# Kernel tuning notes

Hardware: AMD Instinct MI355X
Metric: run time of the kernel (lower is better)

Reference implementation:

```python
import jax, jax.numpy as jnp
from jax import lax

D_MODEL = 1024
BATCH = 16
SEQ = 2048
DEPTH = 1
DEC_BATCH = 8
DEC_SEQ = 64
PAST_LEN = 2048

CHUNK = 64
QUERY_BLOCK = 128
MIX_WIDTH = D_MODEL
RET_HEADS = 4
RET_HEAD_DIM = MIX_WIDTH // 2 // RET_HEADS
RET_WIDTH = RET_HEADS * RET_HEAD_DIM
RET_ROPE_THETA = 10000.0
ATT_HEADS = 8
ATT_HEAD_DIM = (MIX_WIDTH - RET_WIDTH) // ATT_HEADS
ATT_WIDTH = ATT_HEADS * ATT_HEAD_DIM
ATT_KV_HEADS = 2
ATT_ROT_DIM = ATT_HEAD_DIM // 4
ATT_ROPE_THETA = 500000.0
IDX_HEADS = 8
IDX_DIM = 64
IDX_ROT_DIM = IDX_DIM // 4
MAX_TOPK = 256
NORM_EPS = 1e-6
SPLIT_SIZES = (RET_WIDTH, RET_WIDTH, RET_WIDTH, RET_WIDTH,
               ATT_WIDTH, ATT_KV_HEADS * ATT_HEAD_DIM, ATT_KV_HEADS * ATT_HEAD_DIM, ATT_WIDTH,
               IDX_HEADS * IDX_DIM, IDX_DIM, IDX_HEADS)
D_IN = sum(SPLIT_SIZES)
SPLIT_POINTS = tuple(sum(SPLIT_SIZES[:i + 1]) for i in range(len(SPLIT_SIZES) - 1))


def rmsnorm(x, g):
    xf = x.astype(jnp.float32)
    r = lax.rsqrt(jnp.mean(xf * xf, axis=-1, keepdims=True) + NORM_EPS)
    return (xf * r).astype(x.dtype) * g


def rope(x, pos, rot_dim, theta):
    half = rot_dim // 2
    inv = jnp.power(theta, -jnp.arange(half, dtype=jnp.float32) / half)
    ang = pos.astype(jnp.float32)[:, None] * inv[None, :]
    cos = jnp.cos(ang)[None, :, None, :].astype(x.dtype)
    sin = jnp.sin(ang)[None, :, None, :].astype(x.dtype)
    x1 = x[..., :half]
    x2 = x[..., half:rot_dim]
    return jnp.concatenate([x1 * cos - x2 * sin, x2 * cos + x1 * sin, x[..., rot_dim:]], axis=-1)


def retention(q, k, v, s0):
    b, t, h, dk = q.shape
    dv = v.shape[-1]
    c = min(t, CHUNK)
    nc = t // c
    log_gamma = jnp.log1p(-jnp.exp2(-5.0 - jnp.arange(h, dtype=jnp.float32)))
    n = jnp.arange(c, dtype=jnp.float32)
    intra = jnp.exp(log_gamma[:, None, None] * jnp.abs(n[:, None] - n[None, :])).astype(q.dtype)
    to_end = jnp.exp(log_gamma[None, :] * (c - 1.0 - n)[:, None]).astype(q.dtype)
    from_start = jnp.exp(log_gamma[None, :] * (n + 1.0)[:, None]).astype(q.dtype)
    chunk_decay = jnp.exp(log_gamma * c)
    qc = q.reshape(b, nc, c, h, dk)
    kc = k.reshape(b, nc, c, h, dk)
    vc = v.reshape(b, nc, c, h, dv)
    scores = jnp.einsum('bcnhd,bcmhd->bchnm', qc, kc) * intra
    out = jnp.einsum('bchnm,bcmhe->bcnhe', scores, vc)
    kv = jnp.einsum('bcmhd,bcmhe->cbhde', kc * to_end[:, :, None], vc).astype(jnp.float32)

    def step(s, kv_c):
        return s * chunk_decay[None, :, None, None] + kv_c, s

    s_final, s_prev = lax.scan(step, s0.astype(jnp.float32), kv)
    out = out + jnp.einsum('bcnhd,cbhde->bcnhe', qc * from_start[:, :, None], s_prev.astype(q.dtype))
    return out.reshape(b, t, h, dv), s_final.astype(q.dtype)


def dsa_attend(q, qi, wi, qpos, k, v, ki, kpos, topk):
    b, nq, _, hd = q.shape
    logits = jax.nn.relu(jnp.einsum('bqhd,bld->bqhl', qi, ki))
    index = jnp.einsum('bqhl,bqh->bql', logits, wi).astype(jnp.float32)
    admissible = (kpos // CHUNK)[None, :] <= (qpos // CHUNK)[:, None]
    index = jnp.where(admissible[None], index, -jnp.inf)
    top_val, sel = lax.top_k(index, topk)
    valid = jnp.isfinite(top_val)
    gather = jax.vmap(lambda rows, idx: rows[idx])
    kg = gather(k, sel)
    vg = gather(v, sel)
    qg = q.reshape(b, nq, ATT_KV_HEADS, ATT_HEADS // ATT_KV_HEADS, hd)
    s = jnp.einsum('bqkgd,bqnkd->bqkgn', qg, kg).astype(jnp.float32) * (hd ** -0.5)
    s = jnp.where(valid[:, :, None, None, :], s, -jnp.inf)
    p = jax.nn.softmax(s, axis=-1).astype(v.dtype)
    o = jnp.einsum('bqkgn,bqnkd->bqkgd', p, vg)
    return o.reshape(b, nq, ATT_WIDTH)


def mixer_layer(x, pos, ret_state, past_k, past_v, past_ki, norm_g, w_in, ret_gn_g, w_out):
    b, t, _ = x.shape
    h = rmsnorm(x, norm_g)
    proj = jnp.einsum('btd,de->bte', h, w_in)
    rq, rk, rv, rg, aq, ak, av, ag, iq, ik, iw = jnp.split(proj, SPLIT_POINTS, axis=-1)

    rq = rope(rq.reshape(b, t, RET_HEADS, RET_HEAD_DIM), pos, RET_HEAD_DIM, RET_ROPE_THETA)
    rk = rope(rk.reshape(b, t, RET_HEADS, RET_HEAD_DIM), pos, RET_HEAD_DIM, RET_ROPE_THETA) * (RET_HEAD_DIM ** -0.5)
    rv = rv.reshape(b, t, RET_HEADS, RET_HEAD_DIM)
    ro, new_ret = retention(rq, rk, rv, ret_state)
    ro = rmsnorm(ro, ret_gn_g.reshape(RET_HEADS, RET_HEAD_DIM)).reshape(b, t, RET_WIDTH) * jax.nn.silu(rg)

    aq = rope(aq.reshape(b, t, ATT_HEADS, ATT_HEAD_DIM), pos, ATT_ROT_DIM, ATT_ROPE_THETA)
    ak = rope(ak.reshape(b, t, ATT_KV_HEADS, ATT_HEAD_DIM), pos, ATT_ROT_DIM, ATT_ROPE_THETA)
    av = av.reshape(b, t, ATT_KV_HEADS, ATT_HEAD_DIM)
    iq = rope(iq.reshape(b, t, IDX_HEADS, IDX_DIM), pos, IDX_ROT_DIM, ATT_ROPE_THETA)
    ik = rope(ik.reshape(b, t, 1, IDX_DIM), pos, IDX_ROT_DIM, ATT_ROPE_THETA)[:, :, 0]
    iw = iw * (IDX_HEADS ** -0.5 * IDX_DIM ** -0.5)

    if past_k is None:
        n_keys = t
        topk = min(MAX_TOPK, n_keys // 4)
        nb = t // QUERY_BLOCK

        def blocks(a):
            return a.reshape((b, nb, QUERY_BLOCK) + a.shape[2:]).swapaxes(0, 1)

        def attend_block(args):
            qb, qib, wib, posb = args
            return dsa_attend(qb, qib, wib, posb, ak, av, ik, pos, topk)

        ao = lax.map(attend_block, (blocks(aq), blocks(iq), blocks(iw), pos.reshape(nb, QUERY_BLOCK)))
        ao = ao.swapaxes(0, 1).reshape(b, t, ATT_WIDTH)
    else:
        n_keys = past_k.shape[1] + t
        topk = min(MAX_TOPK, n_keys // 4)
        k_all = jnp.concatenate([past_k, ak], axis=1)
        v_all = jnp.concatenate([past_v, av], axis=1)
        ki_all = jnp.concatenate([past_ki, ik], axis=1)
        kpos = jnp.arange(n_keys, dtype=jnp.int32)
        ao = dsa_attend(aq, iq, iw, pos, k_all, v_all, ki_all, kpos, topk)
    ao = ao * jax.nn.silu(ag)

    mix = jnp.einsum('bte,ed->btd', jnp.concatenate([ro, ao], axis=-1), w_out)
    return x + mix, new_ret, ak, av, ik


def setup_inputs(seed: int = 0) -> dict:
    key = jax.random.key(seed)
    ks = jax.random.split(key, 11)
    f32 = jnp.float32
    return {
        'x_prompt': jax.random.normal(ks[0], (BATCH, SEQ, D_MODEL), f32),
        'x_sample': jax.random.normal(ks[1], (DEC_BATCH, DEC_SEQ, D_MODEL), f32),
        'state_ret': 0.05 * jax.random.normal(ks[2], (DEPTH, DEC_BATCH, RET_HEADS, RET_HEAD_DIM, RET_HEAD_DIM), f32),
        'cache_k': jax.random.normal(ks[3], (DEPTH, DEC_BATCH, PAST_LEN, ATT_KV_HEADS, ATT_HEAD_DIM), f32),
        'cache_v': jax.random.normal(ks[4], (DEPTH, DEC_BATCH, PAST_LEN, ATT_KV_HEADS, ATT_HEAD_DIM), f32),
        'cache_kidx': jax.random.normal(ks[5], (DEPTH, DEC_BATCH, PAST_LEN, IDX_DIM), f32),
        'norm_g': 1.0 + 0.05 * jax.random.normal(ks[6], (DEPTH, D_MODEL), f32),
        'w_in': jax.random.normal(ks[7], (DEPTH, D_MODEL, D_IN), f32) * (D_MODEL ** -0.5),
        'ret_gn_g': 1.0 + 0.05 * jax.random.normal(ks[8], (DEPTH, RET_WIDTH), f32),
        'w_out': jax.random.normal(ks[9], (DEPTH, MIX_WIDTH, D_MODEL), f32) * (MIX_WIDTH ** -0.5),
        'final_g': 1.0 + 0.05 * jax.random.normal(ks[10], (D_MODEL,), f32),
    }


def reference(x_prompt, x_sample, state_ret, cache_k, cache_v, cache_kidx, norm_g, w_in, ret_gn_g, w_out, final_g):
    pos_p = jnp.arange(x_prompt.shape[1], dtype=jnp.int32)
    pos_s = PAST_LEN + jnp.arange(x_sample.shape[1], dtype=jnp.int32)
    xp = x_prompt
    xs = x_sample
    ret_p, k_p, v_p, ki_p = [], [], [], []
    ret_s, k_s, v_s, ki_s = [], [], [], []
    for l in range(DEPTH):
        zero_state = jnp.zeros((xp.shape[0], RET_HEADS, RET_HEAD_DIM, RET_HEAD_DIM), xp.dtype)
        xp, sp, kp, vp, ip = mixer_layer(xp, pos_p, zero_state, None, None, None,
                                         norm_g[l], w_in[l], ret_gn_g[l], w_out[l])
        xs, ss, kss, vss, iss = mixer_layer(xs, pos_s, state_ret[l], cache_k[l], cache_v[l], cache_kidx[l],
                                            norm_g[l], w_in[l], ret_gn_g[l], w_out[l])
        ret_p.append(sp); k_p.append(kp); v_p.append(vp); ki_p.append(ip)
        ret_s.append(ss); k_s.append(kss); v_s.append(vss); ki_s.append(iss)
    y_prompt = rmsnorm(xp, final_g)
    y_sample = rmsnorm(xs, final_g)
    return (y_prompt, y_sample,
            jnp.stack(ret_p), jnp.stack(k_p), jnp.stack(v_p), jnp.stack(ki_p),
            jnp.stack(ret_s), jnp.stack(k_s), jnp.stack(v_s), jnp.stack(ki_s))
```

## Files before the change

kernel.hip:

```cpp
#include <hip/hip_runtime.h>
#include <hip/hip_cooperative_groups.h>
#include <stdint.h>
#include <cstdio>
namespace cg = cooperative_groups;

typedef __attribute__((ext_vector_type(8))) short bf16x8;
typedef __attribute__((ext_vector_type(4))) short s16x4;
typedef __attribute__((ext_vector_type(16))) float f32x16;
typedef __attribute__((ext_vector_type(4))) float f32x4;
typedef unsigned short u16;
typedef unsigned long long u64;


#define DI __device__ __forceinline__
#define MFMA32(a, b, c) __builtin_amdgcn_mfma_f32_32x32x16_bf16((a), (b), (c), 0, 0, 0)
#define MFMA16(a, b, c) __builtin_amdgcn_mfma_f32_16x16x32_bf16((a), (b), (c), 0, 0, 0)

#define NTOK 33280
#define NPROMPT 32768
#define LDS_BYTES 163840
#define HALF_LDS 81920
#define LAS __attribute__((address_space(3)))
#define KPITCH 2116

// ... 129 lines not shown
    }
  }
  __syncthreads();
}

DI void phase_prep(const Params& p, int tid) {
  const int gt = blockIdx.x * 512 + tid, GT = gridDim.x * 512;
  const int lane = tid & 63;
  for (int row0 = (gt >> 6) * 2; row0 < NTOK; row0 += (GT >> 6) * 2) {
    f32x4 v[2][4];
#pragma unroll
    for (int rr = 0; rr < 2; ++rr) {
      const float* sp = xrow(p, row0 + rr);
#pragma unroll
      for (int i = 0; i < 4; ++i) v[rr][i] = *(const f32x4*)(sp + i * 256 + lane * 4);
    }
#pragma unroll
    for (int rr = 0; rr < 2; ++rr) {
      float ss = 0.f;
#pragma unroll
      for (int i = 0; i < 4; ++i) ss += v[rr][i][0] * v[rr][i][0] + v[rr][i][1] * v[rr][i][1] + v[rr][i][2] * v[rr][i][2] + v[rr][i][3] * v[rr][i][3];
#pragma unroll
      for (int o = 32; o >= 1; o >>= 1) ss += __shfl_xor(ss, o);
#pragma unroll
      for (int i = 0; i < 4; ++i) *(s16x4*)(p.xb() + (size_t)(row0 + rr) * 1024 + i * 256 + lane * 4) = pack4(v[rr][i]);
      if (lane == 0) p.rinv()[row0 + rr] = rsqrtf(ss * (1.f / 1024.f) + 1e-6f);
    }
  }
  for (int i = gt; i < 4096 * 128; i += GT) {
    int n = i & 4095, kg = i >> 12;
    int sc = n;
    if (n < 1024) { const int P = n & 127; sc = (n & ~127) + 64 * ((P >> 4) & 1) + 16 * (P >> 5) + (P & 15); }
    float a[8];
    const float vmask = (n < 3912) ? 1.f : 0.f; const int scc = (sc < 3912) ? sc : 3911;
#pragma unroll
    for (int j = 0; j < 8; ++j) a[j] = p.w_in[(size_t)(kg * 8 + j) * 3912 + scc] * p.norm_g[kg * 8 + j] * vmask;
    *(bf16x8*)(p.WtIn() + (size_t)n * 1024 + kg * 8) = pack8(a[0], a[1], a[2], a[3], a[4], a[5], a[6], a[7]);
  }
  for (int i = gt; i < 1024 * 128; i += GT) {
    int n = i % 1024, kg = i / 1024;
    float a[8];
#pragma unroll
    for (int j = 0; j < 8; ++j) a[j] = p.w_out[(size_t)(kg * 8 + j) * 1024 + n];
    *(bf16x8*)(p.WtOut() + (size_t)n * 1024 + kg * 8) = pack8(a[0], a[1], a[2], a[3], a[4], a[5], a[6], a[7]);
  }
  for (int i = gt; i < 2112 * 64; i += GT) {
    int pos = i >> 6, k = i & 63;
    float inv = powf(10000.f, -(float)k / 64.f);
    float ang = (float)pos * inv;
    p.cosR()[i] = cosf(ang); p.sinR()[i] = sinf(ang);
  }
  for (int i = gt; i < 2112 * 8; i += GT) {
    int pos = i >> 3, k = i & 7;
    float inv = powf(500000.f, -(float)k / 8.f);
    float ang = (float)pos * inv;
    p.cosA()[i] = cosf(ang); p.sinA()[i] = sinf(ang);
  }
  for (int i = gt; i < 8 * 2048 * 2 * 8; i += GT) {
    int dg = i & 7, kvh = (i >> 3) & 1, t = (i >> 4) & 2047, b = i >> 15;
    const float* s = p.cache_k + ((size_t)(b * 2048 + t) * 2 + kvh) * 64 + dg * 8;
    *(bf16x8*)(p.kaS() + ((size_t)(b * 2 + kvh) * 2112 + t) * 64 + dg * 8) = pack8(s[0], s[1], s[2], s[3], s[4], s[5], s[6], s[7]);
  }
  for (int i = gt; i < 8 * 2 * 256 * 64; i += GT) {
    int d = i & 63, tg = (i >> 6) & 255, kvh = (i >> 14) & 1, b = i >> 15;
    float a[8];
#pragma unroll
    for (int j = 0; j < 8; ++j) a[j] = p.cache_v[((size_t)(b * 2048 + tg * 8 + j) * 2 + kvh) * 64 + d];
    *(bf16x8*)(p.vaTS() + ((size_t)(b * 2 + kvh) * 64 + d) * 2112 + tg * 8) = pack8(a[0], a[1], a[2], a[3], a[4], a[5], a[6], a[7]);
  }
  for (int i = gt; i < 8 * 2048 * 8; i += GT) {
    int dg = i & 7, t = (i >> 3) & 2047, b = i >> 14;
    const float* s = p.cache_kidx + (size_t)(b * 2048 + t) * 64 + dg * 8;
    *(bf16x8*)(p.kiS() + ((size_t)b * 2112 + t) * 64 + dg * 8) = pack8(s[0], s[1], s[2], s[3], s[4], s[5], s[6], s[7]);
  }
}

namespace pg8 {
constexpr int BM = 256, BK = 64, HALF = 128, HTB = HALF * BK * 2, STAGE_BYTES = 8 * HTB, NXCD = 8, WGM = 8;
DI int lds_byte(int r, int c) { const int st = (r >> 4) * 2 + (c >> 5), rr = r & 15, cc = c & 31, ob = rr * 64 + cc * 2; return st * 1024 + (ob ^ (((ob >> 9) & 1) << 5)); }
DI void stage_rc(int b, int& R, int& C) { const int st = b / 1024, sb = b % 1024, swz = sb ^ (((sb >> 9) & 1) << 5); R = (st >> 1) * 16 + swz / 64; C = (st & 1) * 32 + (swz % 64) / 2; }
struct Unit { int pm, pn; };
struct Gemm { const u16* A; const u16* Bt; int M, N, K; };
struct StaticOrder {
  int nM, nN, nwg, G, c; unsigned long long permtab;
  DI void init(int M, int N, int G_, int c_) { nM = M / BM; nN = N / BM; nwg = nM * nN; G = G_; c = c_; permtab = 0xFEDCBA9876543210ull; }
  DI bool next(int i, Unit& u) const {
    const long L = (long)i * G + c; if (L >= nwg) return false;
    int wgid = (int)L; { const int q = nwg / NXCD, r = nwg % NXCD, xcd = wgid % NXCD, off = wgid / NXCD; wgid = (xcd < r ? xcd * (q + 1) : r * (q + 1) + (xcd - r) * q) + off; }
    const int nig = WGM * nN, gid = wgid / nig, fm = gid * WGM, gsz = (nM - fm) < WGM ? (nM - fm) : WGM;
    u.pm = fm + ((wgid % nig) % gsz); u.pn = (int)((permtab >> (4 * ((wgid % nig) / gsz))) & 15ull); return true;
  }
};
template <class Epi>
DI void gemm_phase(LAS unsigned char* lds, const Gemm g, const StaticOrder& S, const Epi& E, int wave_id) {
  const int wid = wave_id; int lane = lane_id(); asm volatile("" : "+v"(lane)); const int tid = wid * 64 + lane;
  const int wr = wid >> 2, wc = wid & 3, fr = lane & 15, fq = lane >> 4;
  const int K = g.K, nt = K / BK;
  unsigned voffA[2], voffB[2];
#pragma unroll
  for (int i = 0; i < 2; ++i) { int R, C; stage_rc(tid * 16 + i * 8192, R, C); voffA[i] = (unsigned)(R * K + C) * 2u; voffB[i] = voffA[i]; }
  const size_t kstep = (size_t)(BK * 2);
  const size_t hstep = (size_t)HALF * K * 2;
  const size_t tstep = 2 * hstep;
  const unsigned ldsw = (unsigned)wid * 1024u;
  const int aoff = lds_byte(wr * 64 + fr, fq * 8), boff = lds_byte(wc * 32 + fr, fq * 8);
#define PG8_SA(b, h) (((b) * 2 + (h)) * HTB)
#define PG8_SB(b, h) ((4 + (b) * 2 + (h)) * HTB)
#define PG8_STAGE(bufoff, gbase, voff) do { _Pragma("unroll") for (int _i = 0; _i < 2; ++_i) \
    __builtin_amdgcn_global_load_lds((const unsigned*)((const char*)(gbase) + (voff)[_i]), (LAS unsigned*)(lds + (bufoff) + ldsw + _i * 8192), 16, 0, 0); } while (0)
#define PG8_LDA(dst, b, h) do { _Pragma("unroll") for (int m = 0; m < 4; ++m) _Pragma("unroll") for (int k = 0; k < 2; ++k) dst[m][k] = *(const LAS bf16x8*)(lds + PG8_SA(b, h) + aoff + m * 2048 + k * 1024); } while (0)
#define PG8_LDB(dst, b, h) do { _Pragma("unroll") for (int n = 0; n < 2; ++n) _Pragma("unroll") for (int k = 0; k < 2; ++k) dst[n][k] = *(const LAS bf16x8*)(lds + PG8_SB(b, h) + boff + n * 2048 + k * 1024); } while (0)
#define PG8_MMA(ai, bj, At, Bt) do { __builtin_amdgcn_s_setprio(1); _Pragma("unroll") for (int m = 0; m < 4; ++m) _Pragma("unroll") for (int n = 0; n < 2; ++n) _Pragma("unroll") for (int k = 0; k < 2; ++k) \
    acc[ai][bj][m][n] = __builtin_amdgcn_mfma_f32_16x16x32_bf16(Bt[n][k], At[m][k], acc[ai][bj][m][n], 0, 0, 0); __builtin_amdgcn_s_setprio(0); } while (0)
#define PG8_WAIT_V(n) asm volatile("s_waitcnt vmcnt(" #n ")" ::: "memory")
#define PG8_WAIT_L(n) asm volatile("s_waitcnt lgkmcnt(" #n ")" ::: "memory")
#define PG8_BAR __builtin_amdgcn_s_barrier()
#define PG8_SCHED __builtin_amdgcn_sched_barrier(0)
  Unit cur, nxt; int ui = 0;
  if (!S.next(0, cur)) return;
  f32x4 acc[2][2][4][2];
#pragma unroll
  for (int a = 0; a < 2; ++a)
#pragma unroll
    for (int b = 0; b < 2; ++b)
#pragma unroll
      for (int m = 0; m < 4; ++m)
#pragma unroll
        for (int n = 0; n < 2; ++n) acc[a][b][m][n] = (f32x4){0.f, 0.f, 0.f, 0.f};
  bf16x8 At[4][2], B0[2][2], B1[2][2];
  const char* cA = (const char*)g.A + (size_t)cur.pm * tstep; const char* cB = (const char*)g.Bt + (size_t)cur.pn * tstep;
  PG8_STAGE(PG8_SB(0, 0), cB, voffB); PG8_STAGE(PG8_SA(0, 0), cA, voffA); PG8_STAGE(PG8_SB(0, 1), cB + hstep, voffB); PG8_STAGE(PG8_SA(0, 1), cA + hstep, voffA);
  if (wr == 1) PG8_BAR;
  PG8_WAIT_V(4); PG8_BAR;
  PG8_STAGE(PG8_SB(1, 0), cB + kstep, voffB); PG8_STAGE(PG8_SA(1, 0), cA + kstep, voffA); PG8_STAGE(PG8_SB(1, 1), cB + hstep + kstep, voffB);
  PG8_WAIT_V(6); PG8_BAR;
  for (;;) {
    const bool has_next = S.next(ui + 1, nxt);
    const char* nA = has_next ? (const char*)g.A + (size_t)nxt.pm * tstep : cA; const char* nB = has_next ? (const char*)g.Bt + (size_t)nxt.pn * tstep : cB;
#ifndef REPK
#define REPK 1
#endif
    for (int rk = 0; rk < REPK; ++rk) {
    const char* nA2 = (rk == REPK - 1) ? nA : cA; const char* nB2 = (rk == REPK - 1) ? nB : cB;
    for (int t = 0; t < nt; t += 2) {
      const bool last = (t == nt - 2);
      const char* a1 = cA + (size_t)(t + 1) * kstep;
      const char* a2 = last ? nA2 : cA + (size_t)(t + 2) * kstep; const char* b2 = last ? nB2 : cB + (size_t)(t + 2) * kstep;
      const char* a3 = a2 + kstep; const char* b3 = b2 + kstep;
      PG8_LDB(B0, 0, 0); PG8_SCHED; PG8_LDA(At, 0, 0); PG8_STAGE(PG8_SA(1, 1), a1 + hstep, voffA);
      PG8_WAIT_L(8); PG8_BAR; PG8_WAIT_L(0); PG8_MMA(0, 0, At, B0); PG8_BAR; PG8_SCHED;
      PG8_LDB(B1, 0, 1); PG8_STAGE(PG8_SB(0, 0), b2, voffB);
      PG8_BAR; PG8_WAIT_L(0); PG8_MMA(0, 1, At, B1); PG8_BAR;
      PG8_LDA(At, 0, 1); PG8_STAGE(PG8_SA(0, 0), a2, voffA);
      PG8_BAR; PG8_WAIT_L(0); PG8_MMA(1, 0, At, B0); PG8_BAR; PG8_SCHED;
      PG8_STAGE(PG8_SB(0, 1), b2 + hstep, voffB);
      PG8_WAIT_V(6); PG8_BAR; PG8_MMA(1, 1, At, B1); PG8_BAR;
      PG8_LDB(B0, 1, 0); PG8_SCHED; PG8_LDA(At, 1, 0); PG8_STAGE(PG8_SA(0, 1), a2 + hstep, voffA);
      PG8_WAIT_L(8); PG8_BAR; PG8_WAIT_L(0); PG8_MMA(0, 0, At, B0); PG8_BAR; PG8_SCHED;
      PG8_LDB(B1, 1, 1); PG8_STAGE(PG8_SB(1, 0), b3, voffB);
      PG8_BAR; PG8_WAIT_L(0); PG8_MMA(0, 1, At, B1); PG8_BAR;
      PG8_LDA(At, 1, 1); PG8_STAGE(PG8_SA(1, 0), a3, voffA);
      PG8_BAR; PG8_WAIT_L(0); PG8_MMA(1, 0, At, B0); PG8_BAR; PG8_SCHED;
      PG8_STAGE(PG8_SB(1, 1), b3 + hstep, voffB);
      PG8_WAIT_V(6); PG8_BAR; PG8_MMA(1, 1, At, B1); PG8_BAR;
    }
    }
    {
      Unit eu = cur; int ewr = wr, ewc = wc; int el = lane_id();
      asm volatile("" : "+s"(eu.pm), "+s"(eu.pn), "+s"(ewr), "+s"(ewc), "+v"(el));
      int efr = el & 15, efq = el >> 4;
#ifndef REPEPI
#define REPEPI 1
#endif
      for (int re = 0; re < REPEPI; ++re) E(acc, eu, ewr, ewc, efr, efq, re);
    }
    if (!has_next) break;
#pragma unroll
    for (int a = 0; a < 2; ++a)
#pragma unroll
      for (int b = 0; b < 2; ++b)
#pragma unroll
        for (int m = 0; m < 4; ++m)
#pragma unroll
          for (int n = 0; n < 2; ++n) acc[a][b][m][n] = (f32x4){0.f, 0.f, 0.f, 0.f};
    cur = nxt; cA = nA; cB = nB; ++ui;
  }
  PG8_WAIT_V(0);
  if (wr == 0) PG8_BAR;
  PG8_BAR;
#undef PG8_SA
#undef PG8_SB
#undef PG8_STAGE
#undef PG8_LDA
#undef PG8_LDB
#undef PG8_MMA
#undef PG8_WAIT_V
#undef PG8_WAIT_L
#undef PG8_BAR
#undef PG8_SCHED
}
}


DI unsigned hx_w(int row, int c8) { return (unsigned)(row * 256 + ((c8 ^ ((row & 15) << 1)) << 3)); }
DI unsigned hx_r(int row, int c16) { return (unsigned)(row * 256 + ((c16 ^ (row & 15)) << 4)); }
#define EPI_BAR() asm volatile("s_waitcnt lgkmcnt(0)\n\ts_barrier" ::: "memory")


struct Epi1 {
  Params p; LAS unsigned char* hl0;
  DI void load_tabs(f32x4 (&tc)[4], f32x4 (&ts)[4], int tclass, int R0, bool samp, int wc, int fr, int fq) const {
    const float* cb = (tclass == 1) ? p.cosR() : p.cosA();
    const float* sb = (tclass == 1) ? p.sinR() : p.sinA();
    const int pitch = (tclass == 1) ? 64 : 8;
    const int coff = (tclass == 1) ? (16 * wc + 4 * fq) : (4 * (fq & 1));
#pragma unroll
    for (int m = 0; m < 4; ++m) {
      const int rowg = R0 + 16 * m + fr;
      const int pos = samp ? 2048 + ((rowg - NPROMPT) & 63) : (rowg & 2047);
      tc[m] = *(const f32x4*)(cb + pos * pitch + coff);
      ts[m] = *(const f32x4*)(sb + pos * pitch + coff);
    }
  }
  template <int AI, int BJ>
  DI void compute(f32x4 (&acc)[2][2][4][2], const f32x4 (&tc)[4], const f32x4 (&ts)[4], int blk, int wc, int fq) const {
    if (blk < 8) {
#pragma unroll
      for (int m = 0; m < 4; ++m) {
        const f32x4 v0 = acc[AI][BJ][m][0], v1 = acc[AI][BJ][m][1];
        f32x4 o0 = v0 * tc[m] - v1 * ts[m], o1 = v1 * tc[m] + v0 * ts[m];
        if (blk >= 4) { o0 *= 0.08838834764831845f; o1 *= 0.08838834764831845f; }
        acc[AI][BJ][m][0] = o0; acc[AI][BJ][m][1] = o1;
      }
    } else if ((blk >= 12 && blk < 16) || (blk >= 22 && blk < 26)) {
#pragma unroll
      for (int m = 0; m < 4; ++m)
#pragma unroll
        for (int n = 0; n < 2; ++n) {
          f32x4 v = acc[AI][BJ][m][n];
          v[0] = siluf(v[0]); v[1] = siluf(v[1]); v[2] = siluf(v[2]); v[3] = siluf(v[3]);
          acc[AI][BJ][m][n] = v;
        }
    } else if ((blk >= 8 && blk < 12) || blk == 21 || blk == 31) {
    } else {
      const bool ropew = ((wc & 1) == 0) && !(blk == 30 && wc >= 2);
      if (ropew) {
#pragma unroll
// ... 106 lines not shown
        *(bf16x8*)(tbp + (unsigned)f * fstr + ch * 8) = v;
      }
      EPI_BAR();
    }
  }
  DI void operator()(f32x4 (&acc)[2][2][4][2], const pg8::Unit& u, int wr, int wc, int fr, int fq, int re) const {
    const bool samp = (u.pm * 256 >= NPROMPT);
    const int tclass = (u.pn < 4) ? 1 : ((u.pn == 8 || u.pn == 9 || u.pn == 10 || u.pn >= 13) ? 2 : 0);
    const int blk0 = u.pn * 2, blk1 = u.pn * 2 + 1;
    float rvv[2][4];
#pragma unroll
    for (int ai = 0; ai < 2; ++ai)
#pragma unroll
      for (int m = 0; m < 4; ++m) rvv[ai][m] = (1.f / REPK) * p.rinv()[u.pm * 256 + ai * 128 + wr * 64 + 16 * m + fr];
    f32x4 tc[4], ts[4];
    load_tabs(tc, ts, tclass, u.pm * 256 + wr * 64, samp, wc, fr, fq);
#pragma unroll
    for (int ai = 0; ai < 2; ++ai)
#pragma unroll
      for (int m = 0; m < 4; ++m)
#pragma unroll
        for (int bj = 0; bj < 2; ++bj)
#pragma unroll
          for (int n = 0; n < 2; ++n) acc[ai][bj][m][n] *= rvv[ai][m];
    compute<0, 0>(acc, tc, ts, blk0, wc, fq);
    compute<0, 1>(acc, tc, ts, blk1, wc, fq);
    load_tabs(tc, ts, tclass, u.pm * 256 + 128 + wr * 64, samp, wc, fr, fq);
    compute<1, 0>(acc, tc, ts, blk0, wc, fq);
    compute<1, 1>(acc, tc, ts, blk1, wc, fq);
    emit<0, 0>(acc, u, blk0, samp, wr, wc, fr, fq);
    emit<0, 1>(acc, u, blk1, samp, wr, wc, fr, fq);
    emit<1, 0>(acc, u, blk0, samp, wr, wc, fr, fq);
    emit<1, 1>(acc, u, blk1, samp, wr, wc, fr, fq);
  }
};

struct Epi2 {
  Params p; unsigned char* hl;
  DI void operator()(f32x4 (&acc)[2][2][4][2], const pg8::Unit& u, int wr, int wc, int fr, int fq, int re) const {
    u16* z = p.gate();
    const int lane = fr + 16 * fq;
#pragma unroll
    for (int ai = 0; ai < 2; ++ai)
#pragma unroll
      for (int bj = 0; bj < 2; ++bj) {
#pragma unroll
        for (int m = 0; m < 4; ++m)
#pragma unroll
          for (int n = 0; n < 2; ++n)
            *(s16x4*)(hl + hx_w(16 * m + fr, 8 * wc + 4 * n + fq)) = pack4(acc[ai][bj][m][n] * (1.f / REPK));
        EPI_BAR();
        const unsigned R0 = u.pm * 256 + ai * 128 + wr * 64;
        const unsigned cb = u.pn * 256 + bj * 128;
#pragma unroll
        for (int i = 0; i < 4; ++i) {
          const int row = 16 * wc + 4 * i + (lane >> 4), c16 = lane & 15;
          const bf16x8 v = *(const bf16x8*)(hl + hx_r(row, c16));
          *(bf16x8*)(z + (R0 + row) * 1024u + cb + c16 * 8) = v;
        }
        EPI_BAR();
      }
  }
};

DI void ret_kv_item(const Params& p, int item, int tid) {
  const int lane = tid & 63, w = tid >> 6, r = lane & 31, hh = lane >> 5;
  const u16 *kT, *vT; int T, c;
  if (item < 2048) { const int bh = item >> 5; c = item & 31; T = 2048; kT = p.krT() + (size_t)bh * 128 * 2048; vT = p.vrT() + (size_t)bh * 128 * 2048; }
  else { const int bh = item - 2048; c = 0; T = 64; kT = p.krT() + (size_t)64 * 128 * 2048 + (size_t)bh * 128 * 64; vT = p.vrT() + (size_t)64 * 128 * 2048 + (size_t)bh * 128 * 64; }
  const int e0 = (w & 1) * 64, d0 = (w >> 1) * 64;
  f32x16 acc[2][2];
  acc[0][0] = zero16(); acc[0][1] = zero16(); acc[1][0] = zero16(); acc[1][1] = zero16();
#pragma unroll
  for (int ks = 0; ks < 4; ++ks) {
    bf16x8 a0 = ldg8(vT + (size_t)(e0 + r) * T + c * 64 + ks * 16 + hh * 8);
    bf16x8 a1 = ldg8(vT + (size_t)(e0 + 32 + r) * T + c * 64 + ks * 16 + hh * 8);
    bf16x8 b0 = ldg8(kT + (size_t)(d0 + r) * T + c * 64 + ks * 16 + hh * 8);
    bf16x8 b1 = ldg8(kT + (size_t)(d0 + 32 + r) * T + c * 64 + ks * 16 + hh * 8);
    acc[0][0] = MFMA32(a0, b0, acc[0][0]);
    acc[0][1] = MFMA32(a0, b1, acc[0][1]);
    acc[1][0] = MFMA32(a1, b0, acc[1][0]);
    acc[1][1] = MFMA32(a1, b1, acc[1][1]);
  }
  float* o = p.kvT() + (size_t)item * 16384;
#pragma unroll
  for (int a = 0; a < 2; ++a)
#pragma unroll
    for (int b = 0; b < 2; ++b)
#pragma unroll
      for (int i = 0; i < 16; ++i)
        o[(e0 + a * 32 + crow(i, hh)) * 128 + d0 + b * 32 + r] = acc[a][b][i];
}

template <int NS>
DI void select_query(const u16* krow, int nj, int lane, u64* dst) {
  unsigned key[NS];
#pragma unroll
  for (int j = 0; j < NS; ++j) { const unsigned k = krow[j * 64 + lane]; key[j] = (j < nj) ? k : 0u; }
  constexpr int NP = (NS + 1) / 2;
  unsigned pk[NP];
#pragma unroll
  for (int i = 0; i < NP; ++i) pk[i] = key[2 * i] | ((2 * i + 1 < NS ? key[2 * i + 1] : 0u) << 16);
  unsigned prefix = 0;
  int cntp = 0;
  const unsigned ones = 0x00010001u;
  for (int bit = 15; bit >= 0; --bit) {
    const unsigned cand = prefix | (1u << bit);
    const unsigned c1 = cand - 1u;
    const unsigned cv = c1 | (c1 << 16);
    unsigned acc0 = 0, acc1 = 0;
#pragma unroll
    for (int i = 0; i < NP; ++i) {
      unsigned d, m;
      asm("v_pk_sub_u16 %0, %1, %2 clamp" : "=v"(d) : "v"(pk[i]), "v"(cv));
      asm("v_pk_min_u16 %0, %1, %2" : "=v"(m) : "v"(d), "v"(ones));
      if (i & 1) acc1 += m; else acc0 += m;
    }
    const unsigned a = acc0 + acc1;
    const int cnt = wave_sum((int)((a & 0xffffu) + (a >> 16)));
    if (cnt >= 256) { prefix = cand; cntp = cnt; }
    if (cnt == 256) break;
  }
  int wlo = 0, whi = 0;
  if (cntp == 256) {
#pragma unroll
    for (int j = 0; j < NS; ++j) {
      const u64 sm = __ballot(key[j] >= prefix);
      if (lane == j) { wlo = (int)(unsigned)sm; whi = (int)(unsigned)(sm >> 32); }
    }
  } else {
    int cgt = 0;
#pragma unroll
    for (int j = 0; j < NS; ++j) cgt += (key[j] > prefix) ? 1 : 0;
    cgt = wave_sum(cgt);
    const int rneed = 256 - cgt;
    int running = 0;
    const u64 lt = (1ull << lane) - 1ull;
#pragma unroll
    for (int j = 0; j < NS; ++j) {
      const bool eq = key[j] == prefix;
      const u64 em = __ballot(eq);
      const int rank = running + __popcll(em & lt);
      const bool sel = (key[j] > prefix) || (eq && rank < rneed);
      const u64 sm = __ballot(sel);
      if (lane == j) { wlo = (int)(unsigned)sm; whi = (int)(unsigned)(sm >> 32); }
      running += __popcll(em);
    }
  }
  if (lane < nj) dst[lane] = ((u64)(unsigned)whi << 32) | (u64)(unsigned)wlo;
}

DI void idx_item(const Params& p, unsigned char* lds, int tid, bool samp, int b, int grp) {
  const int lane = tid & 63, w = tid >> 6;
  const int t0 = grp * 16;
  int L, g0; const u16* ki;
  if (!samp) { const int c = t0 >> 6; L = (c + 1) * 64; g0 = b * 2048 + t0; ki = p.kiP() + (size_t)b * 2048 * 64; }
  else { L = 2112; g0 = NPROMPT + b * 64 + t0; ki = p.kiS() + (size_t)b * 2112 * 64; }
  const int nj = L >> 6;
  if (L <= 256) {
    for (int qq = 0; qq < 4; ++qq) {
      const int q = w * 4 + qq;
      if (lane < nj) p.maskbits()[(size_t)(g0 + q) * 33 + lane] = ~0ull;
    }
    return;
  }
  u16* keys = (u16*)lds;
#ifndef REPMF
#define REPMF 1
#endif
#ifndef REPSEL
#define REPSEL 1
#endif
#ifndef REPKV
#define REPKV 1
#endif
  for (int rmf = 0; rmf < REPMF; ++rmf) {
    const int qn = lane & 15, quad = lane >> 4;
    bf16x8 qf[8][2];
    float wv[8];
#pragma unroll
    for (int h = 0; h < 8; ++h) {
      qf[h][0] = ldg8(p.qi() + (size_t)(g0 + qn) * 512 + h * 64 + quad * 8);
      qf[h][1] = ldg8(p.qi() + (size_t)(g0 + qn) * 512 + h * 64 + 32 + quad * 8);
      wv[h] = p.wi()[(size_t)(g0 + qn) * 8 + h];
    }
    bf16x8 A0[4], A1[4], N0[4], N1[4];
#pragma unroll
    for (int i = 0; i < 4; ++i) {
      const int kt = w + 4 * i;
      A0[i] = ldg8(ki + (size_t)(kt * 16 + qn) * 64 + quad * 8);
      A1[i] = ldg8(ki + (size_t)(kt * 16 + qn) * 64 + 32 + quad * 8);
    }
    for (int base = 0; base < nj; base += 4) {
#pragma unroll
      for (int i = 0; i < 4; ++i) {
        const int t = min(base + 4 + i, nj - 1);
        const int kt = w + 4 * t;
        N0[i] = ldg8(ki + (size_t)(kt * 16 + qn) * 64 + quad * 8);
        N1[i] = ldg8(ki + (size_t)(kt * 16 + qn) * 64 + 32 + quad * 8);
      }
#pragma unroll
      for (int i = 0; i < 4; ++i) {
        const int t = base + i;
        if (t < nj) {
          const int kt = w + 4 * t;
          float idx[4] = {0.f, 0.f, 0.f, 0.f};
#pragma unroll
          for (int h = 0; h < 8; ++h) {
            f32x4 acc = {0.f, 0.f, 0.f, 0.f};
            acc = MFMA16(A0[i], qf[h][0], acc);
            acc = MFMA16(A1[i], qf[h][1], acc);
#pragma unroll
            for (int e = 0; e < 4; ++e) idx[e] += fmaxf(acc[e], 0.f) * wv[h];
          }
          s16x4 kv;
#pragma unroll
          for (int e = 0; e < 4; ++e) {
            _Float16 hv = (_Float16)idx[e];
            u16 bits = __builtin_bit_cast(u16, hv);
            kv[e] = (short)((bits & 0x8000) ? (u16)~bits : (u16)(bits | 0x8000));
          }
          *(s16x4*)(keys + qn * KPITCH + kt * 16 + quad * 4) = kv;
        }
      }
#pragma unroll
      for (int i = 0; i < 4; ++i) { A0[i] = N0[i]; A1[i] = N1[i]; }
    }
  }
  __syncthreads();
  for (int qq = 0; qq < 4 * REPSEL; ++qq) {
    const int q = w * 4 + (qq & 3);
    const u16* krow = keys + q * KPITCH;
    u64* dst = p.maskbits() + (size_t)(g0 + q) * 33;
    if (nj <= 8) select_query<8>(krow, nj, lane, dst);
    else if (nj <= 16) select_query<16>(krow, nj, lane, dst);
    else if (nj <= 24) select_query<24>(krow, nj, lane, dst);
    else select_query<33>(krow, nj, lane, dst);
  }
  __syncthreads();
}

DI void scan_item(const Params& p, int item, int tid) {
  if (item < 1024) {
    const int bh = item >> 4, slab = item & 15;
    const int idx = slab * 1024 + tid * 4;
    const int h = bh & 3;
    const float cd = exp2f(64.f * log2gamma(h));
    f32x4 s = {0.f, 0.f, 0.f, 0.f};
    for (int c0 = 0; c0 < 32; c0 += 8) {
      f32x4 kvb[8];
#pragma unroll
      for (int i = 0; i < 8; ++i) kvb[i] = *(const f32x4*)(p.kvT() + (size_t)(bh * 32 + c0 + i) * 16384 + idx);
#pragma unroll
      for (int i = 0; i < 8; ++i) {
        *(s16x4*)(p.sprevT() + (size_t)(bh * 32 + c0 + i) * 16384 + idx) = pack4(s);
        s = s * cd + kvb[i];
      }
    }
    const int e = idx >> 7, d = idx & 127;
    float* o = p.out + OUT_STP + (size_t)bh * 16384;
#pragma unroll
    for (int j = 0; j < 4; ++j) o[(d + j) * 128 + e] = s[j];
  } else {
    const int it = item - 1024;
    const int bh = it >> 4, slab = it & 15;
    const int idx = slab * 1024 + tid * 4;
    const int h = bh & 3;
    const float cd = exp2f(64.f * log2gamma(h));
    const int e = idx >> 7, d = idx & 127;
    const float* s0 = p.state_ret + (size_t)bh * 16384;
    f32x4 s;
#pragma unroll
    for (int j = 0; j < 4; ++j) s[j] = s0[(d + j) * 128 + e];
    const size_t base = (size_t)(2048 + bh) * 16384 + idx;
    s16x4 o = pack4(s);
    *(s16x4*)(p.sprevT() + base) = o;
    f32x4 kv = *(const f32x4*)(p.kvT() + base);
    s = s * cd + kv;
    float* oo = p.out + OUT_STS + (size_t)bh * 16384;
#pragma unroll
    for (int j = 0; j < 4; ++j) oo[(d + j) * 128 + e] = s[j];
  }
}

DI void attn_item(const Params& p, unsigned char* lds, int tid, bool samp, int b, int c, int kvh, int qh) {
  const int lane = tid & 63, w = tid >> 6, r = lane & 31, hh = lane >> 5;
  const int T = samp ? 2112 : 2048;
  const int nkt = samp ? 33 : c + 1;
  const int g0 = (samp ? NPROMPT + b * 64 : b * 2048 + c * 64) + qh * 32;
  const u16* K = samp ? p.kaS() + (size_t)(b * 2 + kvh) * 2112 * 64 : p.kaP() + (size_t)(b * 2 + kvh) * 2048 * 64;
  const u16* VT = samp ? p.vaTS() + (size_t)(b * 2 + kvh) * 64 * 2112 : p.vaTP() + (size_t)(b * 2 + kvh) * 64 * 2048;
  const int head = kvh * 4 + w;
  u16* Ks = (u16*)lds;
  u16* Vs = Ks + 64 * 72;
  u64* mL = (u64*)(lds + 2 * 9216);
  {
    u64 mv[5];
#pragma unroll
    for (int i = 0; i < 5; ++i) { const int ix = tid + 256 * i; mv[i] = p.maskbits()[(size_t)g0 * 33 + (ix < 32 * 33 ? ix : 32 * 33 - 1)]; }
#pragma unroll
    for (int i = 0; i < 5; ++i) { const int ix = tid + 256 * i; if (ix < 32 * 33) mL[ix] = mv[i]; }
  }
  bf16x8 qf[4];
#pragma unroll
  for (int ks = 0; ks < 4; ++ks) qf[ks] = ldg8(p.qa() + (size_t)(g0 + r) * 512 + head * 64 + ks * 16 + hh * 8);
  f32x16 O[2];
  O[0] = zero16(); O[1] = zero16();
  float mrun = -1e30f, lrun = 0.f;
  const int lrow = tid >> 3, lch = tid & 7;
  bf16x8 pk0, pk1, pv0, pv1, nk0, nk1, nv0, nv1;
  pk0 = ldg8(K + (size_t)(lrow)*64 + lch * 8);
  pk1 = ldg8(K + (size_t)(lrow + 32) * 64 + lch * 8);
  pv0 = ldg8(VT + (size_t)(lrow)*T + lch * 8);
  pv1 = ldg8(VT + (size_t)(lrow + 32) * T + lch * 8);
  nk0 = pk0; nk1 = pk1; nv0 = pv0; nv1 = pv1;
  if (nkt > 1) {
    nk0 = ldg8(K + (size_t)(64 + lrow) * 64 + lch * 8);
    nk1 = ldg8(K + (size_t)(64 + lrow + 32) * 64 + lch * 8);
    nv0 = ldg8(VT + (size_t)(lrow)*T + 64 + lch * 8);
    nv1 = ldg8(VT + (size_t)(lrow + 32) * T + 64 + lch * 8);
  }
  for (int kt = 0; kt < nkt; ++kt) {
    __syncthreads();
    *(bf16x8*)(Ks + lrow * 72 + lch * 8) = pk0;
    *(bf16x8*)(Ks + (lrow + 32) * 72 + lch * 8) = pk1;
    *(bf16x8*)(Vs + lrow * 72 + lch * 8) = pv0;
    *(bf16x8*)(Vs + (lrow + 32) * 72 + lch * 8) = pv1;
    __syncthreads();
    pk0 = nk0; pk1 = nk1; pv0 = nv0; pv1 = nv1;
    if (kt + 2 < nkt) {
      nk0 = ldg8(K + (size_t)((kt + 2) * 64 + lrow) * 64 + lch * 8);
      nk1 = ldg8(K + (size_t)((kt + 2) * 64 + lrow + 32) * 64 + lch * 8);
      nv0 = ldg8(VT + (size_t)(lrow)*T + (kt + 2) * 64 + lch * 8);
      nv1 = ldg8(VT + (size_t)(lrow + 32) * T + (kt + 2) * 64 + lch * 8);
    }
    f32x16 S[2];
#pragma unroll
    for (int st = 0; st < 2; ++st) {
      S[st] = zero16();
#pragma unroll
      for (int ks = 0; ks < 4; ++ks) {
        bf16x8 kf = *(const bf16x8*)(Ks + (st * 32 + r) * 72 + ks * 16 + hh * 8);
        S[st] = MFMA32(kf, qf[ks], S[st]);
      }
    }
    const u64 W = mL[r * 33 + kt];
    const int wl = (int)(((unsigned)W) >> (4 * hh)), wh = (int)(((unsigned)(W >> 32)) >> (4 * hh));
    float mx = fmaxf(S[0][0], S[1][0]);
#pragma unroll
    for (int i = 1; i < 16; ++i) mx = fmaxf(mx, fmaxf(S[0][i], S[1][i]));
    mx = fmaxf(mx, __shfl_xor(mx, 32));
    const float mn = fmaxf(mrun, mx);
    const float alpha = __builtin_amdgcn_exp2f(mrun - mn);
    const bool resc = __any(mn != mrun);
    mrun = mn;
    float ls = 0.f;
#pragma unroll
    for (int st = 0; st < 2; ++st)
#pragma unroll
      for (int i = 0; i < 16; ++i) {
        const int keep = __builtin_amdgcn_sbfe(st ? wh : wl, (i & 3) + 8 * (i >> 2), 1);
        const float pvv = __int_as_float(__float_as_int(__builtin_amdgcn_exp2f(S[st][i] - mn)) & keep);
        S[st][i] = pvv;
        ls += pvv;
      }
    lrun = lrun * alpha + ls;
    if (resc) {
#pragma unroll
      for (int dt = 0; dt < 2; ++dt)
#pragma unroll
        for (int i = 0; i < 16; ++i) O[dt][i] *= alpha;
    }
#pragma unroll
    for (int st = 0; st < 2; ++st)
#pragma unroll
      for (int s2 = 0; s2 < 2; ++s2) {
        bf16x8 pf = pack8(S[st][8 * s2 + 0], S[st][8 * s2 + 1], S[st][8 * s2 + 2], S[st][8 * s2 + 3],
                          S[st][8 * s2 + 4], S[st][8 * s2 + 5], S[st][8 * s2 + 6], S[st][8 * s2 + 7]);
#pragma unroll
        for (int dt = 0; dt < 2; ++dt) {
          s16x4 lo = *(const s16x4*)(Vs + (dt * 32 + r) * 72 + st * 32 + 16 * s2 + 4 * hh);
          s16x4 hi = *(const s16x4*)(Vs + (dt * 32 + r) * 72 + st * 32 + 16 * s2 + 8 + 4 * hh);
          bf16x8 vf = __builtin_shufflevector(lo, hi, 0, 1, 2, 3, 4, 5, 6, 7);
          O[dt] = MFMA32(vf, pf, O[dt]);
        }
      }
  }
  {
    float lt = lrun + __shfl_xor(lrun, 32);
    const float inv = 1.f / lt;
    const u16* grow = p.gate() + (size_t)(g0 + r) * 1024 + 512 + head * 64;
    u16* mrow = p.mix() + (size_t)(g0 + r) * 1024 + 512 + head * 64;
    s16x4 gvv[2][4];
#pragma unroll
    for (int dt = 0; dt < 2; ++dt)
#pragma unroll
      for (int q4 = 0; q4 < 4; ++q4) gvv[dt][q4] = *(const s16x4*)(grow + dt * 32 + 8 * q4 + 4 * hh);
#pragma unroll
    for (int dt = 0; dt < 2; ++dt)
#pragma unroll
      for (int q4 = 0; q4 < 4; ++q4) {
        const int d = dt * 32 + 8 * q4 + 4 * hh;
        f32x4 of;
#pragma unroll
        for (int j = 0; j < 4; ++j) {
          const float gf = __uint_as_float(((unsigned)(u16)gvv[dt][q4][j]) << 16);
          of[j] = O[dt][q4 * 4 + j] * inv * gf;
        }
        *(s16x4*)(mrow + d) = pack4(of);
      }
  }
  __syncthreads();
}

DI void ret_out_item(const Params& p, unsigned char* lds, int item, int tid) {
  const int lane = tid & 63, w = tid >> 6, r = lane & 31, hh = lane >> 5;
  int bh, c, T, g0; const u16* vT;
  if (item < 2048) { bh = item >> 5; c = item & 31; T = 2048; g0 = (bh >> 2) * 2048 + c * 64; vT = p.vrT() + (size_t)bh * 128 * 2048; }
  else { bh = item - 2048; c = 0; T = 64; g0 = NPROMPT + (bh >> 2) * 64; vT = p.vrT() + (size_t)64 * 128 * 2048 + (size_t)bh * 128 * 64; }
  const int h = bh & 3;
  const float l2g = log2gamma(h);
  const int nt = w & 1, eh = w >> 1;
  const int n = nt * 32 + r;
  bf16x8 qf[8], kf[8];
#pragma unroll
  for (int ks = 0; ks < 8; ++ks) qf[ks] = ldg8(p.qr() + (size_t)(g0 + n) * 512 + h * 128 + ks * 16 + hh * 8);
#pragma unroll
  for (int ks = 0; ks < 8; ++ks) kf[ks] = ldg8(p.kr() + (size_t)(g0 + r) * 512 + h * 128 + ks * 16 + hh * 8);
  __builtin_amdgcn_sched_barrier(0);
  bf16x8 pf[2][2];
#pragma unroll
  for (int mt = 0; mt < 2; ++mt) {
    f32x16 S = zero16();
#pragma unroll
    for (int ks = 0; ks < 8; ++ks) S = MFMA32(kf[ks], qf[ks], S);
    if (mt == 0) {
#pragma unroll
      for (int ks = 0; ks < 8; ++ks) kf[ks] = ldg8(p.kr() + (size_t)(g0 + 32 + r) * 512 + h * 128 + ks * 16 + hh * 8);
      __builtin_amdgcn_sched_barrier(0);
    }
#pragma unroll
    for (int i = 0; i < 16; ++i) {
      const int m = mt * 32 + crow(i, hh);
      const int dd = n > m ? n - m : m - n;
      S[i] *= exp2f((float)dd * l2g);
    }
    pf[mt][0] = pack8(S[0], S[1], S[2], S[3], S[4], S[5], S[6], S[7]);
    pf[mt][1] = pack8(S[8], S[9], S[10], S[11], S[12], S[13], S[14], S[15]);
  }
  const float fs = exp2f((float)(n + 1) * l2g);
  const u16* sp = p.sprevT() + (size_t)item * 16384;
  f32x16 tot[2];
  float ss = 0.f;
  s16x4 vlo[2][2][2], vhi[2][2][2];
#pragma unroll
  for (int et = 0; et < 2; ++et)
#pragma unroll
    for (int mt = 0; mt < 2; ++mt)
#pragma unroll
      for (int s2 = 0; s2 < 2; ++s2) {
        const u16* vp = vT + (size_t)((2 * eh + et) * 32 + r) * T + c * 64 + mt * 32 + 16 * s2 + 4 * hh;
        vlo[et][mt][s2] = ldg4(vp); vhi[et][mt][s2] = ldg4(vp + 8);
      }
  __builtin_amdgcn_sched_barrier(0);
#pragma unroll
  for (int et = 0; et < 2; ++et) {
    const int e = (2 * eh + et) * 32 + r;
    bf16x8 sf[8];
#pragma unroll
    for (int ks = 0; ks < 8; ++ks) sf[ks] = ldg8(sp + (size_t)e * 128 + ks * 16 + hh * 8);
    __builtin_amdgcn_sched_barrier(0);
    f32x16 Oi = zero16(), X = zero16();
#pragma unroll
// ... 30 lines not shown
#pragma unroll
  for (int et = 0; et < 2; ++et)
#pragma unroll
    for (int q4 = 0; q4 < 4; ++q4) {
      const int e = (2 * eh + et) * 32 + 8 * q4 + 4 * hh;
      f32x4 of;
#pragma unroll
      for (int j = 0; j < 4; ++j) {
        const float gf = __uint_as_float(((unsigned)(u16)gvv[et][q4][j]) << 16);
        of[j] = tot[et][q4 * 4 + j] * rinv * ggv[et][q4][j] * gf;
      }
      *(s16x4*)(mrow + e) = pack4(of);
    }
}

DI void phase_final(const Params& p, int tid) {
  const int gt = blockIdx.x * 512 + tid, GT = gridDim.x * 512;
  const int lane = tid & 63;
  for (int row0 = (gt >> 6) * 2; row0 < NTOK; row0 += (GT >> 6) * 2) {
    f32x4 v[2][4];
    s16x4 zz[2][4];
#pragma unroll
    for (int rr = 0; rr < 2; ++rr) {
      const float* xr = xrow(p, row0 + rr);
      const u16* zr = p.gate() + (size_t)(row0 + rr) * 1024;
#pragma unroll
      for (int i = 0; i < 4; ++i) { v[rr][i] = *(const f32x4*)(xr + i * 256 + lane * 4); zz[rr][i] = *(const s16x4*)(zr + i * 256 + lane * 4); }
    }
    f32x4 g[4];
#pragma unroll
    for (int i = 0; i < 4; ++i) g[i] = *(const f32x4*)(p.final_g + i * 256 + lane * 4);
#pragma unroll
    for (int rr = 0; rr < 2; ++rr) {
      float ss = 0.f;
#pragma unroll
      for (int i = 0; i < 4; ++i) {
#pragma unroll
        for (int j = 0; j < 4; ++j) v[rr][i][j] += __uint_as_float(((unsigned)(u16)zz[rr][i][j]) << 16);
        ss += v[rr][i][0] * v[rr][i][0] + v[rr][i][1] * v[rr][i][1] + v[rr][i][2] * v[rr][i][2] + v[rr][i][3] * v[rr][i][3];
      }
#pragma unroll
      for (int o = 32; o >= 1; o >>= 1) ss += __shfl_xor(ss, o);
      const float rv = rsqrtf(ss * (1.f / 1024.f) + 1e-6f);
      float* y = p.out + OUT_Y + (size_t)(row0 + rr) * 1024;
#pragma unroll
      for (int i = 0; i < 4; ++i) *(f32x4*)(y + i * 256 + lane * 4) = v[rr][i] * rv * g[i];
    }
  }
}

#ifndef REP0
#define REP0 1
#endif
#ifndef REP1
#define REP1 1
#endif
#ifndef REP2
#define REP2 1
#endif
#ifndef REP3
#define REP3 1
#endif
#ifndef REP4
#define REP4 1
#endif
#ifndef REP5
#define REP5 1
#endif
__global__ void __launch_bounds__(512, 2) fwd_megakernel(Params p) {
  __shared__ __attribute__((aligned(16))) unsigned char lds[LDS_BYTES];
  cg::grid_group grid = cg::this_grid();
  const int wave_id = __builtin_amdgcn_readfirstlane((int)threadIdx.x >> 6);
#define FRESH_TID() int tid = wave_id * 64 + lane_id(); asm volatile("" : "+v"(tid)); const int half = tid >> 8, htid = tid & 255; unsigned char* ldsh = lds + half * HALF_LDS; (void)htid; (void)ldsh;
  if (p.out == nullptr) grid.sync();
  if (wave_id == 0 && lane_id() == 0) (void)xb_add(&p.bar()[XB_XCNT(xb_xcc_id())], 1u);
  for (int rep = 0; rep < REP0; ++rep) {
  { FRESH_TID(); phase_prep(p, tid); }
  xcd_barrier(p.bar(), wave_id);
  }
  for (int rep = 0; rep < REP1; ++rep) {
  {
    FRESH_TID();
    pg8::Gemm g; g.A = p.xb(); g.Bt = p.WtIn(); g.M = NTOK; g.N = 4096; g.K = 1024;
    pg8::StaticOrder S; S.init(g.M, g.N, (int)gridDim.x, (int)blockIdx.x); S.permtab = 0xEFBCD87694105A32ull;
    Epi1 E; E.p = p; E.hl0 = (LAS unsigned char*)lds + pg8::STAGE_BYTES;
    pg8::gemm_phase<Epi1>((LAS unsigned char*)lds, g, S, E, wave_id);
  }
  xcd_barrier(p.bar(), wave_id);
  }
  for (int rep = 0; rep < REP2; ++rep) {
  {
    FRESH_TID();
    for (int it0 = blockIdx.x * 2; it0 < 2080 + 2080; it0 += gridDim.x * 2) {
      const int it = it0 + half;
      int ht = htid; asm volatile("" : "+v"(ht));
      if (it < 2080) {
        const bool samp = it < 32;
        const int j = it - 32;
        const int c = 31 - (j >> 6);
        const int b = samp ? (it >> 2) : ((j & 63) >> 2);
        const int grp = samp ? (it & 3) : (c * 4 + (j & 3));
        idx_item(p, ldsh, ht, samp, b, grp);
      } else { for (int rkv = 0; rkv < REPKV; ++rkv) ret_kv_item(p, it - 2080, ht); }
    }
  }
  xcd_barrier(p.bar(), wave_id);
  }
  for (int rep = 0; rep < REP3; ++rep) {
  {
    FRESH_TID();
    for (int it0 = blockIdx.x * 2; it0 < 1056 + 1536; it0 += gridDim.x * 2) {
      const int it = it0 + half;
      int ht = htid; asm volatile("" : "+v"(ht));
      if (it < 1056) {
        const bool samp = it < 32;
        const int j = it - 32;
        int c = samp ? 0 : 31 - (j >> 6);
        int b = samp ? (it >> 2) : ((j & 63) >> 2);
        int kvh = (it >> 1) & 1;
        if (!samp && gridDim.x == 256) {
          const int jb = (j >> 1) & 255, rnd = j >> 9;
          const int xcd = jb & 7, ii = jb >> 3;
          b = 2 * xcd + (ii & 1); kvh = (ii >> 1) & 1; c = 31 - rnd * 8 - (ii >> 2);
        }
        attn_item(p, ldsh, ht, samp, b, c, kvh, it & 1);
      } else scan_item(p, it - 1056, ht);
    }
  }
  xcd_barrier(p.bar(), wave_id);
  }
  for (int rep = 0; rep < REP4; ++rep) {
  {
    FRESH_TID();
    for (int it0 = blockIdx.x * 2; it0 < 2080 + 1024; it0 += gridDim.x * 2) {
      const int it = it0 + half;
      int ht = htid; asm volatile("" : "+v"(ht));
      if (it < 2080) ret_out_item(p, ldsh, it, ht);
      else {
        const int ia = it - 2080 + 1056;
        const int j = ia - 32;
        int c = 31 - (j >> 6);
        int b = (j & 63) >> 2;
        int kvh = (ia >> 1) & 1;
        if (gridDim.x == 256) {
          const int jb = (j >> 1) & 255, rnd = j >> 9;
          const int xcd = jb & 7, ii = jb >> 3;
          b = 2 * xcd + (ii & 1); kvh = (ii >> 1) & 1; c = 31 - rnd * 8 - (ii >> 2);
        }
        attn_item(p, ldsh, ht, false, b, c, kvh, ia & 1);
      }
    }
  }
  xcd_barrier(p.bar(), wave_id);
  }
  for (int rep = 0; rep < REP5; ++rep) {
  {
    pg8::Gemm g; g.A = p.mix(); g.Bt = p.WtOut(); g.M = NTOK; g.N = 1024; g.K = 1024;
    pg8::StaticOrder S; S.init(g.M, g.N, (int)gridDim.x, (int)blockIdx.x);
    Epi2 E; E.p = p; E.hl = lds + pg8::STAGE_BYTES + (wave_id >> 2) * 16384;
    pg8::gemm_phase<Epi2>((LAS unsigned char*)lds, g, S, E, wave_id);
  }
  xcd_barrier(p.bar(), wave_id);
  }
  { FRESH_TID(); phase_final(p, tid); }
}

extern "C" void kernel_launch(void* const* d_in, const int* in_sizes, int n_in, void* d_out, int out_size, void* d_ws,
// ... 24 lines not shown
```

Before: 1.126 ms.

## Skip padded GEMM column half, store retention KV in bf16, guard softmax divide

The input-projection GEMM scheduler now gives the tail work units to tile column 15, which is treated as partly padding. For that column it skips the MFMAs for the second B half, cutting work in a tile that is partly unused. Per-chunk retention KV products are now written and read as bf16 instead of fp32, which halves that intermediate traffic at some cost in precision. A small floor on the attention softmax denominator prevents division by zero.

```diff
diff --git a/kernel.hip b/kernel.hip
--- a/kernel.hip
+++ b/kernel.hip
@@ -235,13 +235,22 @@
 struct Unit { int pm, pn; };
 struct Gemm { const u16* A; const u16* Bt; int M, N, K; };
 struct StaticOrder {
-  int nM, nN, nwg, G, c; unsigned long long permtab;
-  DI void init(int M, int N, int G_, int c_) { nM = M / BM; nN = N / BM; nwg = nM * nN; G = G_; c = c_; permtab = 0xFEDCBA9876543210ull; }
+  int nM, nN, nwg, G, c, padtile; unsigned long long permtab;
+  DI void init(int M, int N, int G_, int c_) { nM = M / BM; nN = N / BM; nwg = nM * nN; G = G_; c = c_; permtab = 0xFEDCBA9876543210ull; padtile = -1; }
+  DI void map(int L, Unit& u) const {
+    int wgid = L; { const int q = nwg / NXCD, r = nwg % NXCD, xcd = wgid % NXCD, off = wgid / NXCD; wgid = (xcd < r ? xcd * (q + 1) : r * (q + 1) + (xcd - r) * q) + off; }
+    const int nig = WGM * nN, gid = wgid / nig, fm = gid * WGM, gsz = (nM - fm) < WGM ? (nM - fm) : WGM;
+    u.pm = fm + ((wgid % nig) % gsz); u.pn = (int)((permtab >> (4 * ((wgid % nig) / gsz))) & 15ull);
+  }
   DI bool next(int i, Unit& u) const {
-    const long L = (long)i * G + c; if (L >= nwg) return false;
-    int wgid = (int)L; { const int q = nwg / NXCD, r = nwg % NXCD, xcd = wgid % NXCD, off = wgid / NXCD; wgid = (xcd < r ? xcd * (q + 1) : r * (q + 1) + (xcd - r) * q) + off; }
-    const int nig = WGM * nN, gid = wgid / nig, fm = gid * WGM, gsz = (nM - fm) < WGM ? (nM - fm) : WGM;
-    u.pm = fm + ((wgid % nig) % gsz); u.pn = (int)((permtab >> (4 * ((wgid % nig) / gsz))) & 15ull); return true;
+    const long Ll = (long)i * G + c; if (Ll >= nwg) return false;
+    const int L = (int)Ll;
+    if (padtile < 0) { map(L, u); return true; }
+    const int tail = nwg % G, base = nwg - tail;
+    if (L >= base) { u.pm = L - base; u.pn = padtile; return true; }
+    map(L, u);
+    for (int it = 0; it < 64 && u.pn == padtile && u.pm < tail; ++it) map(base + u.pm, u);
+    return true;
   }
 };
 template <class Epi>
@@ -293,6 +302,7 @@
 #ifndef REPK
 #define REPK 1
 #endif
+    const bool skip1 = (S.padtile >= 0) && (cur.pn == S.padtile);
     for (int rk = 0; rk < REPK; ++rk) {
     const char* nA2 = (rk == REPK - 1) ? nA : cA; const char* nB2 = (rk == REPK - 1) ? nB : cB;
     for (int t = 0; t < nt; t += 2) {
@@ -303,19 +313,19 @@
       PG8_LDB(B0, 0, 0); PG8_SCHED; PG8_LDA(At, 0, 0); PG8_STAGE(PG8_SA(1, 1), a1 + hstep, voffA);
       PG8_WAIT_L(8); PG8_BAR; PG8_WAIT_L(0); PG8_MMA(0, 0, At, B0); PG8_BAR; PG8_SCHED;
       PG8_LDB(B1, 0, 1); PG8_STAGE(PG8_SB(0, 0), b2, voffB);
-      PG8_BAR; PG8_WAIT_L(0); PG8_MMA(0, 1, At, B1); PG8_BAR;
+      PG8_BAR; PG8_WAIT_L(0); if (!skip1) PG8_MMA(0, 1, At, B1); PG8_BAR;
       PG8_LDA(At, 0, 1); PG8_STAGE(PG8_SA(0, 0), a2, voffA);
       PG8_BAR; PG8_WAIT_L(0); PG8_MMA(1, 0, At, B0); PG8_BAR; PG8_SCHED;
       PG8_STAGE(PG8_SB(0, 1), b2 + hstep, voffB);
-      PG8_WAIT_V(6); PG8_BAR; PG8_MMA(1, 1, At, B1); PG8_BAR;
+      PG8_WAIT_V(6); PG8_BAR; if (!skip1) PG8_MMA(1, 1, At, B1); PG8_BAR;
       PG8_LDB(B0, 1, 0); PG8_SCHED; PG8_LDA(At, 1, 0); PG8_STAGE(PG8_SA(0, 1), a2 + hstep, voffA);
       PG8_WAIT_L(8); PG8_BAR; PG8_WAIT_L(0); PG8_MMA(0, 0, At, B0); PG8_BAR; PG8_SCHED;
       PG8_LDB(B1, 1, 1); PG8_STAGE(PG8_SB(1, 0), b3, voffB);
-      PG8_BAR; PG8_WAIT_L(0); PG8_MMA(0, 1, At, B1); PG8_BAR;
+      PG8_BAR; PG8_WAIT_L(0); if (!skip1) PG8_MMA(0, 1, At, B1); PG8_BAR;
       PG8_LDA(At, 1, 1); PG8_STAGE(PG8_SA(1, 0), a3, voffA);
       PG8_BAR; PG8_WAIT_L(0); PG8_MMA(1, 0, At, B0); PG8_BAR; PG8_SCHED;
       PG8_STAGE(PG8_SB(1, 1), b3 + hstep, voffB);
-      PG8_WAIT_V(6); PG8_BAR; PG8_MMA(1, 1, At, B1); PG8_BAR;
+      PG8_WAIT_V(6); PG8_BAR; if (!skip1) PG8_MMA(1, 1, At, B1); PG8_BAR;
     }
     }
     {
@@ -588,14 +598,14 @@
     acc[1][0] = MFMA32(a1, b0, acc[1][0]);
     acc[1][1] = MFMA32(a1, b1, acc[1][1]);
   }
-  float* o = p.kvT() + (size_t)item * 16384;
+  u16* o = (u16*)p.kvT() + (size_t)item * 16384;
 #pragma unroll
   for (int a = 0; a < 2; ++a)
 #pragma unroll
     for (int b = 0; b < 2; ++b)
 #pragma unroll
       for (int i = 0; i < 16; ++i)
-        o[(e0 + a * 32 + crow(i, hh)) * 128 + d0 + b * 32 + r] = acc[a][b][i];
+        o[(e0 + a * 32 + crow(i, hh)) * 128 + d0 + b * 32 + r] = f2bf(acc[a][b][i]);
 }
 
 template <int NS>
@@ -756,7 +766,11 @@
     for (int c0 = 0; c0 < 32; c0 += 8) {
       f32x4 kvb[8];
 #pragma unroll
-      for (int i = 0; i < 8; ++i) kvb[i] = *(const f32x4*)(p.kvT() + (size_t)(bh * 32 + c0 + i) * 16384 + idx);
+      for (int i = 0; i < 8; ++i) {
+        const s16x4 kk = *(const s16x4*)((const u16*)p.kvT() + (size_t)(bh * 32 + c0 + i) * 16384 + idx);
+#pragma unroll
+        for (int j = 0; j < 4; ++j) kvb[i][j] = __uint_as_float(((unsigned)(u16)kk[j]) << 16);
+      }
 #pragma unroll
       for (int i = 0; i < 8; ++i) {
         *(s16x4*)(p.sprevT() + (size_t)(bh * 32 + c0 + i) * 16384 + idx) = pack4(s);
@@ -781,7 +795,10 @@
     const size_t base = (size_t)(2048 + bh) * 16384 + idx;
     s16x4 o = pack4(s);
     *(s16x4*)(p.sprevT() + base) = o;
-    f32x4 kv = *(const f32x4*)(p.kvT() + base);
+    const s16x4 kk = *(const s16x4*)((const u16*)p.kvT() + base);
+    f32x4 kv;
+#pragma unroll
+    for (int j = 0; j < 4; ++j) kv[j] = __uint_as_float(((unsigned)(u16)kk[j]) << 16);
     s = s * cd + kv;
     float* oo = p.out + OUT_STS + (size_t)bh * 16384;
 #pragma unroll
@@ -894,7 +911,7 @@
   }
   {
     float lt = lrun + __shfl_xor(lrun, 32);
-    const float inv = 1.f / lt;
+    const float inv = 1.f / fmaxf(lt, 1e-30f);
     const u16* grow = p.gate() + (size_t)(g0 + r) * 1024 + 512 + head * 64;
     u16* mrow = p.mix() + (size_t)(g0 + r) * 1024 + 512 + head * 64;
     s16x4 gvv[2][4];
@@ -1091,7 +1108,7 @@
   {
     FRESH_TID();
     pg8::Gemm g; g.A = p.xb(); g.Bt = p.WtIn(); g.M = NTOK; g.N = 4096; g.K = 1024;
-    pg8::StaticOrder S; S.init(g.M, g.N, (int)gridDim.x, (int)blockIdx.x); S.permtab = 0xEFBCD87694105A32ull;
+    pg8::StaticOrder S; S.init(g.M, g.N, (int)gridDim.x, (int)blockIdx.x); S.permtab = 0xEFBCD87694105A32ull; S.padtile = 15;
     Epi1 E; E.p = p; E.hl0 = (LAS unsigned char*)lds + pg8::STAGE_BYTES;
     pg8::gemm_phase<Epi1>((LAS unsigned char*)lds, g, S, E, wave_id);
   }
```

Result: faster. 1.103 ms (-2.0%).
